# Performance work log

Hardware: AMD Instinct MI355X
Metric: run time of the kernel (lower is better)

Reference implementation:

```python
import math
import jax, jax.numpy as jnp
from jax import lax
import numpy as np

D_MODEL = 1024
BATCH = 4
SEQ = 8192
DEPTH = 2

GRID_W = 64
CTX_LEN = 256
HY_CH = 512
HY_ORDER = 2
HY_EMB = 33
HY_BANDS = (HY_EMB - 1) // 2
HY_FFN = 64
HY_SHORT = 3
HY_DECAY_MIN = math.log(100.0) / 1.5
HY_DECAY_MAX = math.log(100.0) / 0.3
NA_HEADS = 8
NA_HD = 64
NA_WIN_R = 8
NA_WIN_C = 16
NA_QCB = 16
NA_KCB = 32
MLA_HEADS = 8
MLA_Q_RANK = 384
MLA_KV_RANK = 256
MLA_NOPE = 64
MLA_ROPE = 32
MLA_V = 96
ROPE_THETA = 10000.0
Q_BLOCK = 128
FN_CH = 256
FN_GROUPS = 4
FN_GD = FN_CH // FN_GROUPS
D_FF = 4 * D_MODEL
N_EVEN = (DEPTH + 1) // 2
N_ODD = DEPTH // 2
ALPHA = (2.0 * DEPTH) ** 0.25
OUT_SCALE = (8.0 * DEPTH) ** -0.25
LN_EPS = 1e-5


def _norm_stats(x):
    xf = x.astype(jnp.float32)
    mu = jnp.mean(xf, -1, keepdims=True)
    var = jnp.mean(jnp.square(xf - mu), -1, keepdims=True)
    return (xf - mu) * lax.rsqrt(var + LN_EPS)


def _layer_norm(x, g, b):
    return (_norm_stats(x) * g + b).astype(x.dtype)


def _modulate(x, shift, scale):
    return (_norm_stats(x) * (1.0 + scale) + shift).astype(x.dtype)


def _rms_norm(x, g):
    xf = x.astype(jnp.float32)
    y = xf * lax.rsqrt(jnp.mean(jnp.square(xf), -1, keepdims=True) + LN_EPS)
    return (y * g).astype(x.dtype)


def _mlp(h, w1, w2):
    return jnp.square(jax.nn.relu(h @ w1)) @ w2


def _dense_attention(q, k, v, scale):
    s = jnp.einsum('bhqd,bhkd->bhqk', q, k).astype(jnp.float32) * scale
    p = jax.nn.softmax(s, axis=-1).astype(v.dtype)
    return jnp.einsum('bhqk,bhkd->bhqd', p, v)


def _short_conv(u, w):
    L = u.shape[1]
    up = jnp.pad(u, ((0, 0), (1, 1), (0, 0)))
    return up[:, :L] * w[0] + up[:, 1:L + 1] * w[1] + up[:, 2:] * w[2]


def _hyena_filters(L, w1, b1, freq, w2, b2, w3, log_decay):
    pos = jnp.arange(L, dtype=jnp.float32)
    t = pos / max(L - 1, 1)
    w = 2.0 * math.pi * pos / L
    f = jnp.linspace(1e-4, HY_BANDS - 1, HY_BANDS, dtype=jnp.float32)
    ang = w[:, None] * f[None, :]
    z = jnp.concatenate([t[:, None], jnp.cos(ang), -jnp.sin(ang)], -1).astype(w1.dtype)
    hid = jnp.sin(freq * (z @ w1 + b1))
    hid = jnp.sin(freq * (hid @ w2 + b2))
    h = hid @ w3
    decay = jnp.exp(-t[:, None] * jnp.exp(log_decay.astype(jnp.float32)))
    return h * decay.astype(h.dtype)


def _bidir_long_conv(z, h_fwd, h_bwd, skip):
    L = z.shape[1]
    filt = jnp.concatenate([h_fwd, jnp.zeros_like(h_fwd[:1]), h_bwd[:0:-1]], 0)
    zf = jnp.fft.rfft(z.astype(jnp.float32), n=2 * L, axis=1)
    hf = jnp.fft.rfft(filt.astype(jnp.float32), n=2 * L, axis=0)
    y = jnp.fft.irfft(zf * hf[None], n=2 * L, axis=1)[:, :L]
    return (y + z.astype(jnp.float32) * skip.astype(jnp.float32)).astype(z.dtype)


def _hyena(u, conv_w, w1, b1, freq, w2, b2, w3, log_decay, skip):
    L = u.shape[1]
    x1, x2, v = jnp.split(_short_conv(u, conv_w), 3, axis=-1)
    h = _hyena_filters(L, w1, b1, freq, w2, b2, w3, log_decay).reshape(L, HY_ORDER, 2, HY_CH)
    z = x1 * _bidir_long_conv(v, h[:, 0, 0], h[:, 0, 1], skip[0])
    return x2 * _bidir_long_conv(z, h[:, 1, 0], h[:, 1, 1], skip[1])


def _natten(q, k, v, kc, vc, rpb):
    B, L, _ = q.shape
    rows = L // GRID_W
    kr = min(NA_WIN_R, rows)
    shp = (B, rows, GRID_W, NA_HEADS, NA_HD)
    qg, kg, vg = q.reshape(shp), k.reshape(shp), v.reshape(shp)
    ncb = GRID_W // NA_QCB
    qcol = np.arange(GRID_W).reshape(ncb, NA_QCB)
    cs = np.clip(qcol - NA_WIN_C // 2, 0, GRID_W - NA_WIN_C)
    kb = np.clip(np.arange(ncb) * NA_QCB - NA_WIN_C // 2, 0, GRID_W - NA_KCB)
    kcol = kb[:, None] + np.arange(NA_KCB)[None, :]
    col_mask = (kcol[:, None, :] >= cs[..., None]) & (kcol[:, None, :] < cs[..., None] + NA_WIN_C)
    dc_idx = np.clip(kcol[:, None, :] - qcol[..., None] + NA_WIN_C - 1, 0, 2 * NA_WIN_C - 2)
    rpb_c = rpb[:, :, dc_idx]
    scale = NA_HD ** -0.5
    nlat = kr * NA_KCB

    def row_fn(r):
        rs = jnp.clip(r - kr // 2, 0, rows - kr)
        k_blk = lax.dynamic_slice_in_dim(kg, rs, kr, axis=1)[:, :, kcol]
        v_blk = lax.dynamic_slice_in_dim(vg, rs, kr, axis=1)[:, :, kcol]
        q_row = qg[:, r].reshape(B, ncb, NA_QCB, NA_HEADS, NA_HD)
        s_lat = jnp.einsum('bjqhd,brjkhd->bhjqrk', q_row, k_blk).astype(jnp.float32) * scale
        dr = rs + jnp.arange(kr) - r + NA_WIN_R - 1
        bias = jnp.take(rpb_c, dr, axis=1).transpose(0, 2, 3, 1, 4).astype(jnp.float32)
        s_lat = jnp.where(col_mask[:, :, None, :], s_lat + bias, -jnp.inf)
        s_lat = s_lat.reshape(B, NA_HEADS, ncb, NA_QCB, nlat)
        s_ctx = jnp.einsum('bjqhd,bkhd->bhjqk', q_row, kc).astype(jnp.float32) * scale
        p = jax.nn.softmax(jnp.concatenate([s_lat, s_ctx], -1), axis=-1).astype(v.dtype)
        p_lat = p[..., :nlat].reshape(B, NA_HEADS, ncb, NA_QCB, kr, NA_KCB)
        o = jnp.einsum('bhjqrk,brjkhd->bjqhd', p_lat, v_blk) + jnp.einsum('bhjqk,bkhd->bjqhd', p[..., nlat:], vc)
        return o.reshape(B, GRID_W, NA_HEADS * NA_HD)

    out = lax.map(row_fn, jnp.arange(rows))
    return out.transpose(1, 0, 2, 3).reshape(B, L, NA_HEADS * NA_HD)


def _mixer_ab(h, hc, need_ctx, w_in, w_out, conv_w, w1, b1, freq, w2, b2, w3, log_decay, skip, rpb):
    B, L, _ = h.shape
    Lc = hc.shape[1]
    n_hy = 3 * HY_CH
    na_w = NA_HEADS * NA_HD
    hy_args = (conv_w, w1, b1, freq, w2, b2, w3, log_decay, skip)
    u = h @ w_in
    q, k, v = jnp.split(u[..., n_hy:], 3, axis=-1)
    if need_ctx:
        uc = hc @ w_in
        kvc = uc[..., n_hy + na_w:]
    else:
        kvc = hc @ w_in[:, n_hy + na_w:]
    kc, vc = jnp.split(kvc, 2, axis=-1)
    kc = kc.reshape(B, Lc, NA_HEADS, NA_HD)
    vc = vc.reshape(B, Lc, NA_HEADS, NA_HD)
    y_hy = _hyena(u[..., :n_hy], *hy_args)
    y_na = _natten(q, k, v, kc, vc, rpb)
    yl = jnp.concatenate([y_hy, y_na], -1) @ w_out
    if not need_ctx:
        return yl, None
    qc = uc[..., n_hy:n_hy + na_w].reshape(B, Lc, NA_HEADS, NA_HD).transpose(0, 2, 1, 3)
    yc_na = _dense_attention(qc, kc.transpose(0, 2, 1, 3), vc.transpose(0, 2, 1, 3), NA_HD ** -0.5)
    yc_na = yc_na.transpose(0, 2, 1, 3).reshape(B, Lc, na_w)
    yc_hy = _hyena(uc[..., :n_hy], *hy_args)
    yc = jnp.concatenate([yc_hy, yc_na], -1) @ w_out
    return yl, yc


def _axial_rope_tables(L):
    t = jnp.arange(L, dtype=jnp.int32)
    rows = (t // GRID_W).astype(jnp.float32)
    cols = (t % GRID_W).astype(jnp.float32)
    half = MLA_ROPE // 2
    inv = ROPE_THETA ** (-jnp.arange(0, half, 2, dtype=jnp.float32) / half)
    ar = rows[:, None] * inv[None, :]
    ac = cols[:, None] * inv[None, :]
    ang = jnp.concatenate([ar, ar, ac, ac], -1)
    return jnp.cos(ang), jnp.sin(ang)


def _rotate(x, cos, sin):
    qd = MLA_ROPE // 4
    xf = x.astype(jnp.float32)
    a, b, c2, d = xf[..., :qd], xf[..., qd:2 * qd], xf[..., 2 * qd:3 * qd], xf[..., 3 * qd:]
    rot = jnp.concatenate([-b, a, -d, c2], -1)
    return (xf * cos + rot * sin).astype(x.dtype)


def _mla_q(cq, g, w_uq, rope):
    B, L, _ = cq.shape
    q = (_rms_norm(cq, g) @ w_uq).reshape(B, L, MLA_HEADS, MLA_NOPE + MLA_ROPE)
    q_nope, q_pe = q[..., :MLA_NOPE], q[..., MLA_NOPE:]
    if rope is not None:
        q_pe = _rotate(q_pe, *rope)
    return jnp.concatenate([q_nope, q_pe], -1).transpose(0, 2, 1, 3)


def _mla_kv(ckv, kpe, g, w_ukv, rope):
    B, L, _ = ckv.shape
    kv = (_rms_norm(ckv, g) @ w_ukv).reshape(B, L, MLA_HEADS, MLA_NOPE + MLA_V)
    k_nope, v = kv[..., :MLA_NOPE], kv[..., MLA_NOPE:]
    if rope is not None:
        kpe = _rotate(kpe, *rope)
    k_pe = jnp.broadcast_to(kpe[:, :, None, :], (B, L, MLA_HEADS, MLA_ROPE))
    k = jnp.concatenate([k_nope, k_pe], -1)
    return k.transpose(0, 2, 1, 3), v.transpose(0, 2, 1, 3)


def _mla_blocked_attention(q, k, v, kc, vc):
    B, H, L, dq = q.shape
    nb = L // Q_BLOCK
    scale = dq ** -0.5
    qb = q.reshape(B, H, nb, Q_BLOCK, dq).transpose(2, 0, 1, 3, 4)

    def block(qi):
        s = jnp.concatenate([jnp.einsum('bhqd,bhkd->bhqk', qi, k), jnp.einsum('bhqd,bhkd->bhqk', qi, kc)], -1)
        p = jax.nn.softmax(s.astype(jnp.float32) * scale, axis=-1).astype(v.dtype)
        return jnp.einsum('bhqk,bhkd->bhqd', p[..., :L], v) + jnp.einsum('bhqk,bhkd->bhqd', p[..., L:], vc)

    o = lax.map(block, qb)
    return o.transpose(1, 0, 3, 2, 4).reshape(B, L, H * MLA_V)


def _fnet(u, g, b):
    B, L, _ = u.shape
    ug = _layer_norm(u.reshape(B, L, FN_GROUPS, FN_GD), g.reshape(FN_GROUPS, FN_GD), b.reshape(FN_GROUPS, FN_GD))
    y = jnp.fft.fft2(ug.astype(jnp.float32), axes=(1, 3), norm='ortho').real
    return y.astype(u.dtype).reshape(B, L, FN_CH)


def _mixer_cd(h, hc, need_ctx, w_in, w_out, q_norm, w_uq, kv_norm, w_ukv, fn_g, fn_b):
    B, L, _ = h.shape
    Lc = hc.shape[1]
    o_kv = MLA_Q_RANK
    o_pe = o_kv + MLA_KV_RANK
    o_fn = o_pe + MLA_ROPE
    cos, sin = _axial_rope_tables(L)
    u = h @ w_in
    q = _mla_q(u[..., :o_kv], q_norm, w_uq, (cos[:, None, :], sin[:, None, :]))
    k, v = _mla_kv(u[..., o_kv:o_pe], u[..., o_pe:o_fn], kv_norm, w_ukv, (cos, sin))
    kvc = hc @ w_in[:, o_kv:o_fn]
    kc, vc = _mla_kv(kvc[..., :MLA_KV_RANK], kvc[..., MLA_KV_RANK:], kv_norm, w_ukv, None)
# ... rest of the reference not shown
```

## Files before the change

### kernel.hip

```cpp
#include <hip/hip_runtime.h>
#include <hip/hip_cooperative_groups.h>
#include <cstdio>
namespace cg = cooperative_groups;

#define DI __device__ __forceinline__
typedef unsigned short u16;
typedef unsigned int u32;
using bf16x8 = __attribute__((ext_vector_type(8))) short;
using f32x4 = __attribute__((ext_vector_type(4))) float;
using f32x16 = __attribute__((ext_vector_type(16))) float;
using U4 = __attribute__((ext_vector_type(4))) unsigned int;
using U2 = __attribute__((ext_vector_type(2))) unsigned int;
using F4 = __attribute__((ext_vector_type(4))) float;
#define mk4(a, b, c, d) (U4{(u32)(a), (u32)(b), (u32)(c), (u32)(d)})
#define mk2(a, b) (U2{(u32)(a), (u32)(b)})
#define mkf4(a, b, c, d) (F4{(a), (b), (c), (d)})

constexpr int NB = 4, SEQL = 8192, LC = 256;
constexpr int NLAT = NB * SEQL;
constexpr int NCTX = NB * LC;
constexpr int R = NLAT + NCTX;
constexpr int LT = SEQL + LC;
constexpr float ALPHA = 1.4142135623730951f;
constexpr float LN_EPS = 1e-5f;
// ... 22 lines not shown
constexpr size_t O_A1 = O_UQK;
constexpr size_t O_U1 = O_UQK;
constexpr size_t O_Q = O_U1 + (size_t)R * 1024 * 2;
constexpr size_t O_KB = O_Q + (size_t)NLAT * 768 * 2;
constexpr size_t O_VT1 = O_KB + 32ull * LT * 96 * 2;
constexpr size_t O_XT = O_VT1 + 32ull * LT * 96 * 2;
constexpr size_t O_Y1 = O_D;
constexpr size_t WS_NEED = O_A1 + (size_t)R * 4096 * 2;
constexpr size_t O_BAR = (WS_NEED + 255) & ~(size_t)255;
static_assert(O_BAR + 256 <= 536870912ull, "ws too large");
static_assert(O_TLAT + 2ull * 512 * 16384 * 2 <= WS_NEED, "l0 region");
static_assert(O_XT + 1024ull * 16384 * 2 <= WS_NEED, "l1 region");

constexpr int SMEM_BYTES = 73728 + 1024;

struct Params {
  const float *x, *c, *ctx, *c_ctx, *mod_w, *mod_b, *ln_g, *ln_b, *mlp_w1, *mlp_w2, *ab_w_in, *ab_w_out, *hy_conv_w,
      *hy_w1, *hy_b1, *hy_freq, *hy_w2, *hy_b2, *hy_w3, *hy_log_decay, *hy_skip, *na_rpb, *cd_w_in, *cd_w_out,
      *mla_q_norm, *mla_w_uq, *mla_kv_norm, *mla_w_ukv, *fn_g, *fn_b;
  float* out;
  char* ws;
};

DI int tidx() { int t = __builtin_amdgcn_workitem_id_x(); asm volatile("" : "+v"(t)); return t; }
DI int bidx() { int b = __builtin_amdgcn_workgroup_id_x(); asm volatile("" : "+s"(b)); return b; }
DI char* wsp(const Params& p) { char* w = p.ws; asm volatile("" : "+s"(w)); return w; }

DI u32 pack2(float a, float b) { u32 r; asm("v_cvt_pk_bf16_f32 %0, %1, %2" : "=v"(r) : "v"(a), "v"(b)); return r; }
DI u16 f2bf(float x) { return (u16)pack2(x, 0.f); }
DI float bf2f(u16 h) { return __uint_as_float(((u32)h) << 16); }
DI float wave_sum(float v) {
#pragma unroll
  for (int o = 32; o >= 1; o >>= 1) v += __shfl_xor(v, o);
  return v;
}
DI f32x4 mfma16(bf16x8 a, bf16x8 b, f32x4 c) { return __builtin_amdgcn_mfma_f32_16x16x32_bf16(a, b, c, 0, 0, 0); }
DI f32x16 mfma32(bf16x8 a, bf16x8 b, f32x16 c) { return __builtin_amdgcn_mfma_f32_32x32x16_bf16(a, b, c, 0, 0, 0); }

DI const float* modp(const Params& p, int l, int bidx) { return (const float*)(wsp(p) + O_MOD) + ((size_t)l * 5 + bidx) * 6144; }
DI int bidx_of(int m) { return m < NLAT ? (m >> 13) : 4; }
DI void bs_of(int m, int& b, int& s) {
  if (m < NLAT) { b = m >> 13; s = m & 8191; }
  else { int t = m - NLAT; b = t >> 8; s = SEQL + (t & 255); }
}

constexpr int BK = 64, LROW = BK + 8;
constexpr int STAGE_U16 = 2 * 128 * LROW;

// ... 92 lines not shown
    *(U4*)(d) = r0; *(U4*)(d + 32 * LROW) = r1; *(U4*)(d + 64 * LROW) = r2; *(U4*)(d + 96 * LROW) = r3;
  }
};

template <bool SWAP>
DI void gemm_compute(f32x4 (&acc)[4][4], const u16* sA, const u16* sB, int wm, int wn, int r16, int g) {
#pragma unroll
  for (int ks = 0; ks < 2; ++ks) {
    bf16x8 a[4], b[4];
#pragma unroll
    for (int i = 0; i < 4; ++i) a[i] = *(const bf16x8*)(sA + (wm * 64 + i * 16 + r16) * LROW + ks * 32 + g * 8);
#pragma unroll
    for (int j = 0; j < 4; ++j) b[j] = *(const bf16x8*)(sB + (wn * 64 + j * 16 + r16) * LROW + ks * 32 + g * 8);
#pragma unroll
    for (int i = 0; i < 4; ++i)
#pragma unroll
      for (int j = 0; j < 4; ++j) {
        if (SWAP) acc[i][j] = mfma16(b[j], a[i], acc[i][j]);
        else acc[i][j] = mfma16(a[i], b[j], acc[i][j]);
      }
  }
}

template <bool SWAP, class AL, class EP>
DI void gemm_tile(AL& al0, const u16* __restrict__ Bt, int ldb, int K, int m0, int n0, EP& ep, char* smem) {
  const int tid = tidx(), lane = tid & 63, w = tid >> 6, wm = w >> 1, wn = w & 1, r16 = lane & 15, g = lane >> 4;
  u16* sbase = (u16*)smem;
  f32x4 acc[4][4];
#pragma unroll
  for (int i = 0; i < 4; ++i)
#pragma unroll
    for (int j = 0; j < 4; ++j) acc[i][j] = f32x4{0.f, 0.f, 0.f, 0.f};
  AL al1 = al0;
  BLoadRow bl0, bl1; bl0.B = Bt; bl0.ldb = ldb; bl1.B = Bt; bl1.ldb = ldb;
  const int nk = K / BK;
  al0.fetch(m0, 0, tid); bl0.fetch(n0, 0, tid);
  al1.fetch(m0, BK, tid); bl1.fetch(n0, BK, tid);
  __syncthreads();
  al0.commit(sbase, tid); bl0.commit(sbase + 128 * LROW, tid);
  __syncthreads();
  u16* const sA0 = sbase; u16* const sB0 = sbase + 128 * LROW;
  u16* const sA1 = sbase + STAGE_U16; u16* const sB1 = sA1 + 128 * LROW;
  for (int kt = 0; kt < nk; kt += 2) {
    if (kt + 2 < nk) { al0.fetch(m0, (kt + 2) * BK, tid); bl0.fetch(n0, (kt + 2) * BK, tid); }
    gemm_compute<SWAP>(acc, sA0, sB0, wm, wn, r16, g);
    al1.commit(sA1, tid); bl1.commit(sB1, tid);
    __syncthreads();
    if (kt + 3 < nk) { al1.fetch(m0, (kt + 3) * BK, tid); bl1.fetch(n0, (kt + 3) * BK, tid); }
    gemm_compute<SWAP>(acc, sA1, sB1, wm, wn, r16, g);
    if (kt + 2 < nk) { al0.commit(sA0, tid); bl0.commit(sB0, tid); }
    __syncthreads();
  }
#pragma unroll
  for (int i = 0; i < 4; ++i)
#pragma unroll
    for (int j = 0; j < 4; ++j) {
      if (SWAP) ep.apply_t(m0 + wm * 64 + i * 16 + r16, n0 + wn * 64 + j * 16 + g * 4, acc[i][j]);
      else ep.apply(m0 + wm * 64 + i * 16 + g * 4, n0 + wn * 64 + j * 16 + r16, acc[i][j]);
    }
}

struct EpWin0 {
  u16 *uhyT, *uqk, *vT;
  DI void apply_t(int m, int nb, f32x4 v) { *(U2*)(uqk + (size_t)m * 1024 + (nb - 1536)) = mk2(pack2(v[0], v[1]), pack2(v[2], v[3])); }
  DI void apply(int mb, int n, f32x4 v) {
    int b, s; bs_of(mb, b, s);
    if (n < 1536) {
      U2 o = mk2(pack2(v[0], v[1]), pack2(v[2], v[3]));
      *(U2*)(uhyT + ((size_t)(b * 1536 + n)) * LT + s) = o;
    } else if (n < 2560) {
#pragma unroll
      for (int r = 0; r < 4; ++r) uqk[(size_t)(mb + r) * 1024 + (n - 1536)] = f2bf(v[r]);
    } else {
      U2 o = mk2(pack2(v[0], v[1]), pack2(v[2], v[3]));
      *(U2*)(vT + ((size_t)(b * 512 + (n - 2560))) * LT + s) = o;
    }
  }
};
struct EpResid {
  const float* xlat; const float* xctx; float* S; const float* mod; int goff;
  DI void apply_t(int m, int nb, f32x4 v) {
// ... 225 lines not shown
      if (pp == 0) val = (dir == 0) ? (val + skipv) : 0.f;
      st[pos * 256 + tid] = f2bf(val);
    }
    __syncthreads();
#pragma unroll 1
    for (int k = 0; k < 32; ++k) {
      int cl = (tid >> 5) + 8 * k, pos = tid & 31, colw = cc * 256 + cl, pp = p0 + pos;
      int conv2 = colw >> 10, dir2 = (colw >> 9) & 1, c2 = colw & 511;
      u16 v = st[pos * 256 + cl];
      u16* dstp = Tg + (size_t)(conv2 * 512 + c2) * TgLen;
      if (dir2 == 0) dstp[Lf - pp] = v;
      else if (pp > 0) dstp[Lf + pp] = v;
      else dstp[0] = 0;
    }
    __syncthreads();
  }
}

constexpr int NT_TR = 768 + 256 + 1024 + 1024 + 1024 + 1024 + 256 + 256 + 72 + 80;
constexpr int N_PREP = NT_TR + 48 + 256 + 8;

DI void phase_prep(const Params& p, char* smem) {
  char* ws = wsp(p);
  for (int it = bidx(); it < N_PREP; it += gridDim.x) {
    __syncthreads();
    int t = it;
    if (t < NT_TR) {
      const float* src; int K, N, Nv; u16* dst; const float* gk = nullptr;
      if (t < 768) { src = p.ab_w_in; K = 1024; N = 3072; Nv = 3072; dst = (u16*)(ws + O_WT_ABIN); }
      else if ((t -= 768) < 256) { src = p.ab_w_out; K = 1024; N = 1024; Nv = 1024; dst = (u16*)(ws + O_WT_ABOUT); }
      else if ((t -= 256) < 2048) { int l = t >> 10; t &= 1023; src = p.mlp_w1 + (size_t)l * 1024 * 4096; K = 1024; N = 4096; Nv = 4096; dst = (u16*)(ws + O_WT_W1) + (size_t)l * 4096 * 1024; }
      else if ((t -= 2048) < 2048) { int l = t >> 10; t &= 1023; src = p.mlp_w2 + (size_t)l * 1024 * 4096; K = 4096; N = 1024; Nv = 1024; dst = (u16*)(ws + O_WT_W2) + (size_t)l * 4096 * 1024; }
      else if ((t -= 2048) < 256) { src = p.cd_w_in; K = 1024; N = 1024; Nv = 928; dst = (u16*)(ws + O_WT_CDIN); }
      else if ((t -= 256) < 256) { src = p.cd_w_out; K = 1024; N = 1024; Nv = 1024; dst = (u16*)(ws + O_WT_CDOUT); }
      else if ((t -= 256) < 72) { src = p.mla_w_uq; K = 384; N = 768; Nv = 768; dst = (u16*)(ws + O_WT_UQ); gk = p.mla_q_norm; }
      else { t -= 72; src = p.mla_w_ukv; K = 256; N = 1280; Nv = 1280; dst = (u16*)(ws + O_WT_UKV); gk = p.mla_kv_norm; }
      tr_tile(src, K, N, Nv, dst, gk, t, smem);
      continue;
    }
    t -= NT_TR;
    if (t < 48) { mod_item(p, t, smem); continue; }
    t -= 48;
    int Lf = SEQL; u16* Tg = (u16*)(ws + O_TLAT);
    if (t >= 256) { t -= 256; Lf = LC; Tg = (u16*)(ws + O_TCTX); }
    filt_item(p, smem, Lf, t * 32, Tg);
  }
}

template <bool FROM_IN, bool AFFINE, bool MOD>
DI void phase_ln(const Params& p, int nrows, const float* g, const float* bb, float* dst, bool dst_is_S, int lmod, int shoff,
                 int scoff) {
  const int lane = tidx() & 63, wv = tidx() >> 6;
  const int gw = bidx() * 4 + wv, nw = gridDim.x * 4;
  float* S = (float*)(wsp(p) + O_S);
  u16* hbuf = (u16*)(wsp(p) + O_HBUF);
  for (int m = gw; m < nrows; m += nw) {
    const float* src;
    if (FROM_IN) src = (m < NLAT) ? p.x + (size_t)m * 1024 : p.ctx + (size_t)(m - NLAT) * 1024;
    else src = S + (size_t)m * 1024;
    float v[16];
#pragma unroll
    for (int i = 0; i < 4; ++i) {
      F4 q = *(const F4*)(src + i * 256 + lane * 4);
      v[4 * i] = q.x; v[4 * i + 1] = q.y; v[4 * i + 2] = q.z; v[4 * i + 3] = q.w;
    }
    if (AFFINE) {
      float s = 0.f;
#pragma unroll
      for (int i = 0; i < 16; ++i) s += v[i];
      float mu = wave_sum(s) * (1.f / 1024.f);
      float q2 = 0.f;
#pragma unroll
      for (int i = 0; i < 16; ++i) { float d = v[i] - mu; q2 += d * d; }
      float rstd = rsqrtf(wave_sum(q2) * (1.f / 1024.f) + LN_EPS);
      float* drow = dst_is_S ? (S + (size_t)m * 1024) : (dst + (size_t)m * 1024);
#pragma unroll
// ... 204 lines not shown
        float bias = rpb[dr * 31 + dc];
        a[q] = valid ? (a[q] * 0.125f + bias) * LOG2E : NEG;
      }
    } else {
#pragma unroll
      for (int q = 0; q < 4; ++q) a[q] = a[q] * (0.125f * LOG2E);
    }
    S[nt] = a;
  }
  float mx[4], sm[4];
#pragma unroll
  for (int q = 0; q < 4; ++q) {
    float m = NEG;
#pragma unroll
    for (int nt = 0; nt < 32; ++nt) m = fmaxf(m, S[nt][q]);
    m = fmaxf(m, __shfl_xor(m, 1)); m = fmaxf(m, __shfl_xor(m, 2)); m = fmaxf(m, __shfl_xor(m, 4)); m = fmaxf(m, __shfl_xor(m, 8));
    mx[q] = m; sm[q] = 0.f;
  }
#pragma unroll
  for (int nt = 0; nt < 32; ++nt) {
    if (nt < 16 && !lat) continue;
#pragma unroll
    for (int q = 0; q < 4; ++q) {
      float pv = exp2f(S[nt][q] - mx[q]);
      u16 pb = f2bf(pv);
      sm[q] += bf2f(pb);
      Pw[(4 * g + q) * 520 + 16 * nt + r16] = pb;
    }
  }
#pragma unroll
  for (int q = 0; q < 4; ++q) {
    float s = sm[q];
    s += __shfl_xor(s, 1); s += __shfl_xor(s, 2); s += __shfl_xor(s, 4); s += __shfl_xor(s, 8);
    sm[q] = 1.f / s;
  }
  __syncthreads();
  f32x4 O[4];
#pragma unroll
  for (int nt = 0; nt < 4; ++nt) O[nt] = f32x4{0.f, 0.f, 0.f, 0.f};
#pragma unroll
  for (int ks = 0; ks < 16; ++ks) {
    if (ks < 8 && !lat) continue;
    bf16x8 pa = *(const bf16x8*)(Pw + r16 * 520 + 32 * ks + 8 * g);
    size_t vcol = ks < 8 ? (size_t)(rs + ks) * 64 + kb + 8 * g : (size_t)SEQL + 32 * (ks - 8) + 8 * g;
#pragma unroll
    for (int nt = 0; nt < 4; ++nt) {
      bf16x8 vb = *(const bf16x8*)(vT + ((size_t)(b * 512 + h * 64 + 16 * nt + r16)) * LT + vcol);
// ... 52 lines not shown
    const u16* sK = sb + (kt & 1) * MLA_STAGE;
    const u16* sV = sK + 64 * SK_ROW;
    if (kt + 1 < NKT) MLA_FETCH(kt + 1);
    f32x16 S[2];
#pragma unroll
    for (int mt = 0; mt < 2; ++mt) {
      f32x16 a;
#pragma unroll
      for (int i = 0; i < 16; ++i) a[i] = 0.f;
#pragma unroll
      for (int ks = 0; ks < 6; ++ks) {
        bf16x8 kf = *(const bf16x8*)(sK + (32 * mt + c32) * SK_ROW + 16 * ks + 8 * h2);
        a = mfma32(kf, qf[ks], a);
      }
      S[mt] = a;
    }
    float mx = -1e30f;
#pragma unroll
    for (int mt = 0; mt < 2; ++mt)
#pragma unroll
      for (int i = 0; i < 16; ++i) mx = fmaxf(mx, S[mt][i]);
    mx = fmaxf(mx, __shfl_xor(mx, 32));
    float mnew = fmaxf(mrun, mx);
    float alpha = exp2f(mrun - mnew);
    mrun = mnew;
    float ps = 0.f;
    bf16x8 pf[4];
#pragma unroll
    for (int mt = 0; mt < 2; ++mt)
#pragma unroll
      for (int s = 0; s < 2; ++s) {
        float e[8];
#pragma unroll
        for (int jj = 0; jj < 8; ++jj) { e[jj] = exp2f(S[mt][8 * s + jj] - mnew); ps += e[jj]; }
        U4 q = mk4(pack2(e[0], e[1]), pack2(e[2], e[3]), pack2(e[4], e[5]), pack2(e[6], e[7]));
        pf[mt * 2 + s] = __builtin_bit_cast(bf16x8, q);
      }
    lrun = lrun * alpha + ps;
#pragma unroll
    for (int d = 0; d < 3; ++d)
#pragma unroll
      for (int i = 0; i < 16; ++i) O[d][i] *= alpha;
#pragma unroll
    for (int kk = 0; kk < 4; ++kk) {
      int keybase = 16 * kk + 4 * h2;
#pragma unroll
      for (int d = 0; d < 3; ++d) {
        const u16* vp = sV + (32 * d + c32) * SV_ROW + keybase;
        U2 lo = *(const U2*)(vp), hi = *(const U2*)(vp + 8);
        U4 q = mk4(lo.x, lo.y, hi.x, hi.y);
        O[d] = mfma32(__builtin_bit_cast(bf16x8, q), pf[kk], O[d]);
      }
    }
    if (kt + 1 < NKT) MLA_COMMIT(sb + ((kt + 1) & 1) * MLA_STAGE);
    __syncthreads();
  }
  float l = lrun + __shfl_xor(lrun, 32);
  float inv = 1.f / l;
#pragma unroll
  for (int d = 0; d < 3; ++d)
#pragma unroll
    for (int i4 = 0; i4 < 4; ++i4) {
      int dd = 32 * d + 8 * i4 + 4 * h2;
      U2 o = mk2(pack2(O[d][4 * i4] * inv, O[d][4 * i4 + 1] * inv), pack2(O[d][4 * i4 + 2] * inv, O[d][4 * i4 + 3] * inv));
      *(U2*)(Y1 + (size_t)qrow * 1024 + h * 96 + dd) = o;
// ... 78 lines not shown
  }
  __syncthreads();
}

#ifndef REP_MLA
#define REP_MLA 1
#endif
#ifndef REP_TOEP
#define REP_TOEP 1
#endif
#ifndef REP_MLP1
#define REP_MLP1 1
#endif
#ifndef REP_NAT
#define REP_NAT 1
#endif
#ifndef REP_FNG
#define REP_FNG 1
#endif
#ifndef REP_WIN
#define REP_WIN 1
#endif

__global__ void __launch_bounds__(256, 2) mega(Params p) {
  cg::grid_group grid = cg::this_grid();
  __shared__ __attribute__((aligned(16))) char smem[SMEM_BYTES];
  char* ws = wsp(p);
  const int nblk = gridDim.x, bid = bidx();
  float* S = (float*)(ws + O_S);
  u16* hbuf = (u16*)(ws + O_HBUF);
  unsigned* barp = (unsigned*)(ws + O_BAR);
  unsigned bar_target = 0;
#define SYNC() gbar(barp, bar_target, (unsigned)nblk)

  phase_prep(p, smem);
  grid.sync();
  phase_ln<true, false, true>(p, R, nullptr, nullptr, nullptr, false, 0, 0, 1024);
  SYNC();

  for (int l = 0; l < 2; ++l) {
    const int rows = (l == 0) ? R : NLAT;
    const float* mod = modp(p, l, 0);
    if (l == 0) {
      {
        ALoadRow al; al.A = hbuf; al.lda = 1024;
        EpWin0 ep; ep.uhyT = (u16*)(ws + O_UHYT); ep.uqk = (u16*)(ws + O_UQK); ep.vT = (u16*)(ws + O_VT0);
        const int ntile = (R / 128) * 24;
        for (int rep = 0; rep < REP_WIN; ++rep) for (int t = bid; t < ntile; t += nblk) {
          int nt = t % 24;
          if (nt >= 12 && nt < 20) gemm_tile<true>(al, (const u16*)(ws + O_WT_ABIN), 1024, 1024, (t / 24) * 128, nt * 128, ep, smem);
          else gemm_tile<false>(al, (const u16*)(ws + O_WT_ABIN), 1024, 1024, (t / 24) * 128, nt * 128, ep, smem);
        }
      }
      SYNC();
      {
        const int n_toep = 1024, n_na = 4096, n_nac = 128, n_tc = 512;
        for (int it = bid; it < n_toep + n_na + n_nac + n_tc; it += nblk) {
          __syncthreads();
          int t = it;
          if (t < n_toep) { for (int rep = 0; rep < REP_TOEP; ++rep) { __syncthreads(); toep_item(p, smem, 0, t >> 1, t & 1); } continue; }
          t -= n_toep;
          u16* Pw = (u16*)smem + (tidx() >> 6) * (16 * 520);
          if (t < n_na) { int b = t >> 10, r = (t >> 3) & 127, h = t & 7; for (int rep = 0; rep < REP_NAT; ++rep) { __syncthreads(); natten_wave(p, Pw, b, h, true, r, tidx() >> 6, 0); } continue; }
          t -= n_na;
          if (t < n_nac) { int b = t >> 5, h = (t >> 2) & 7, q4 = t & 3; natten_wave(p, Pw, b, h, false, 0, 0, q4 * 4 + (tidx() >> 6)); continue; }
          t -= n_nac;
          toep_ctx_item(p, smem, 0, t);
        }
      }
      SYNC();
      {
        for (int it = bid; it < 1024 + 512; it += nblk) {
          __syncthreads();
          if (it < 1024) { for (int rep = 0; rep < REP_TOEP; ++rep) { __syncthreads(); toep_item(p, smem, 1, it >> 1, it & 1); } }
          else toep_ctx_item(p, smem, 1, it - 1024);
        }
      }
      SYNC();
      {
        ALoadMix al; al.YT = (const u16*)(ws + O_YHYT); al.YN = (const u16*)(ws + O_YNA);
        EpResid ep; ep.xlat = p.x; ep.xctx = p.ctx; ep.S = S; ep.mod = mod; ep.goff = 2048;
        const int ntile = (R / 128) * 8;
        for (int t = bid; t < ntile; t += nblk) gemm_tile<true>(al, (const u16*)(ws + O_WT_ABOUT), 1024, 1024, (t / 8) * 128, (t % 8) * 128, ep, smem);
      }
      SYNC();
    } else {
      {
        ALoadRow al; al.A = hbuf; al.lda = 1024;
        EpPlain ep; ep.dst = (u16*)(ws + O_U1); ep.ld = 1024;
        const int ntile = (R / 128) * 8;
        for (int t = bid; t < ntile; t += nblk) gemm_tile<true>(al, (const u16*)(ws + O_WT_CDIN), 1024, 1024, (t / 8) * 128, (t % 8) * 128, ep, smem);
      }
      SYNC();
      {
        const int n_q = (NLAT / 128) * 6, n_kv = (R / 128) * 10, n_kpe = R / 64, n_f1 = NLAT / 64;
        float* srow = (float*)(smem + 73728);
        const u16* u1 = (const u16*)(ws + O_U1);
        for (int it = bid; it < n_q + n_kv + n_kpe + n_f1; it += nblk) {
          __syncthreads();
          int t = it;
          if (t < n_q) {
            int m0 = (t / 6) * 128, n0 = (t % 6) * 128;
            rms_rows(u1, 1024, 384, m0, srow);
            ALoadRow al; al.A = u1; al.lda = 1024;
            EpQ ep; ep.q = (u16*)(ws + O_Q); ep.srow = srow; ep.m0 = m0;
            gemm_tile<true>(al, (const u16*)(ws + O_WT_UQ), 384, 384, m0, n0, ep, smem);
            continue;
          }
          t -= n_q;
          if (t < n_kv) {
            int m0 = (t / 10) * 128, n0 = (t % 10) * 128;
            rms_rows(u1 + 384, 1024, 256, m0, srow);
            ALoadRow al; al.A = u1 + 384; al.lda = 1024;
            EpKV ep; ep.kb = (u16*)(ws + O_KB); ep.vT = (u16*)(ws + O_VT1); ep.srow = srow; ep.m0 = m0;
            gemm_tile<false>(al, (const u16*)(ws + O_WT_UKV), 256, 256, m0, n0, ep, smem);
            continue;
          }
          t -= n_kv;
          if (t < n_kpe) { kpe_item(p, t); continue; }
          t -= n_kpe;
          fnet1_item(p, smem, t);
        }
      }
      SYNC();
      {
        const int n_mla = 2048, n_fn = 512;
        for (int it = bid; it < n_mla + n_fn; it += nblk) {
          __syncthreads();
          if (it < n_mla) { int b = it >> 9, h = (it >> 6) & 7, qb = it & 63; for (int rep = 0; rep < REP_MLA; ++rep) { __syncthreads(); mla_item(p, smem, b, h, qb); } continue; }
          int t = it - n_mla;
          ALoadDFT al;
          EpFnet ep; ep.y1 = (u16*)(ws + O_Y1);
          for (int rep = 0; rep < REP_FNG; ++rep) gemm_tile<true>(al, (const u16*)(ws + O_XT), 16384, 16384, (t >> 3) * 128, (t & 7) * 128, ep, smem);
        }
      }
      SYNC();
      {
        ALoadRow al; al.A = (const u16*)(ws + O_Y1); al.lda = 1024;
        EpResid ep; ep.xlat = S; ep.xctx = S + (size_t)NLAT * 1024; ep.S = S; ep.mod = mod; ep.goff = 2048;
        const int ntile = (NLAT / 128) * 8;
        for (int t = bid; t < ntile; t += nblk) gemm_tile<true>(al, (const u16*)(ws + O_WT_CDOUT), 1024, 1024, (t / 8) * 128, (t % 8) * 128, ep, smem);
      }
      SYNC();
    }
    phase_ln<false, true, true>(p, rows, p.ln_g + (size_t)(l * 2 + 0) * 1024, p.ln_b + (size_t)(l * 2 + 0) * 1024, nullptr, true, l, 3072, 4096);
    SYNC();
    {
      ALoadRow al; al.A = hbuf; al.lda = 1024;
      EpRelu2 ep; ep.a1 = (u16*)(ws + O_A1);
      const int ntile = (rows / 128) * 32;
      const u16* W = (const u16*)(ws + O_WT_W1) + (size_t)l * 4096 * 1024;
      for (int rep = 0; rep < REP_MLP1; ++rep) for (int t = bid; t < ntile; t += nblk) gemm_tile<true>(al, W, 1024, 1024, (t / 32) * 128, (t % 32) * 128, ep, smem);
    }
    SYNC();
    {
      ALoadRow al; al.A = (const u16*)(ws + O_A1); al.lda = 4096;
      EpResid ep; ep.xlat = S; ep.xctx = S + (size_t)NLAT * 1024; ep.S = S; ep.mod = mod; ep.goff = 5120;
      const int ntile = (rows / 128) * 8;
      const u16* W = (const u16*)(ws + O_WT_W2) + (size_t)l * 4096 * 1024;
      for (int t = bid; t < ntile; t += nblk) gemm_tile<true>(al, W, 4096, 4096, (t / 8) * 128, (t % 8) * 128, ep, smem);
    }
    SYNC();
    if (l == 0) phase_ln<false, true, true>(p, R, p.ln_g + 1024, p.ln_b + 1024, nullptr, true, 1, 0, 1024);
    else phase_ln<false, true, false>(p, NLAT, p.ln_g + 3 * 1024, p.ln_b + 3 * 1024, p.out, false, 0, 0, 0);
    if (l == 0) SYNC();
  }
}

extern "C" void kernel_launch(void* const* d_in, const int* in_sizes, int n_in, void* d_out, int out_size, void* d_ws,
                              size_t ws_size, hipStream_t stream) {
  static int grid_blocks = 0;
  if (!grid_blocks) {
    int dev = 0, cus = 0, per_cu = 0;
    hipGetDevice(&dev);
    hipDeviceGetAttribute(&cus, hipDeviceAttributeMultiprocessorCount, dev);
    hipOccupancyMaxActiveBlocksPerMultiprocessor(&per_cu, mega, 256, 0);
    if (per_cu > 2) per_cu = 2;
    if (per_cu < 1) per_cu = 1;
    grid_blocks = cus * per_cu;
  }
  Params p{};
  const float** f = (const float**)&p;
  for (int i = 0; i < 30; ++i) f[i] = (const float*)d_in[i];
  p.out = (float*)d_out;
  p.ws = (char*)d_ws;
  hipMemsetAsync((char*)d_ws + O_BAR, 0, 256, stream);
  void* args[] = {&p};
  hipError_t e = hipLaunchCooperativeKernel((void*)mega, dim3(grid_blocks), dim3(256), args, 0, stream);
  if (e != hipSuccess) fprintf(stderr, "cooperative launch failed: %s (grid %d)\n", hipGetErrorString(e), grid_blocks);
}
```

Before: 7.742 ms.

## Merge block pairs into 512-thread blocks and use 256x256 GEMM tiles for large GEMMs

The persistent cooperative kernel now launches one 512-thread block per CU instead of two 256-thread blocks. Each half acts as a virtual block with its own shared-memory slice, so the non-GEMM phases keep their old work split. The large latent-row GEMMs switch to a new 256x256 tile that uses the whole block and both LDS slices, giving more operand reuse per loaded element. Context rows are handled separately with the old 128x128 tiles. It also adds hardware exp2 intrinsics, skips the attention rescale when alpha is 1, and removes the REP loops. The risk is higher register pressure from the 8x4 accumulator at 512 threads and a tail-load imbalance from the coarser tiles.

```diff
diff --git a/kernel.hip b/kernel.hip
--- a/kernel.hip
+++ b/kernel.hip
@@ -68,8 +68,12 @@
   char* ws;
 };
 
-DI int tidx() { int t = __builtin_amdgcn_workitem_id_x(); asm volatile("" : "+v"(t)); return t; }
-DI int bidx() { int b = __builtin_amdgcn_workgroup_id_x(); asm volatile("" : "+s"(b)); return b; }
+DI int tidx() { int t = __builtin_amdgcn_workitem_id_x() & 255; asm volatile("" : "+v"(t)); return t; }
+DI int tid512() { int t = __builtin_amdgcn_workitem_id_x(); asm volatile("" : "+v"(t)); return t; }
+DI int halfx() { return __builtin_amdgcn_readfirstlane(__builtin_amdgcn_workitem_id_x() >> 8); }
+DI int bidx() { int b = __builtin_amdgcn_workgroup_id_x() * 2 + halfx(); asm volatile("" : "+s"(b)); return b; }
+DI int rbidx() { int b = __builtin_amdgcn_workgroup_id_x(); asm volatile("" : "+s"(b)); return b; }
+#define NVB ((int)gridDim.x * 2)
 DI char* wsp(const Params& p) { char* w = p.ws; asm volatile("" : "+s"(w)); return w; }
 
 DI u32 pack2(float a, float b) { u32 r; asm("v_cvt_pk_bf16_f32 %0, %1, %2" : "=v"(r) : "v"(a), "v"(b)); return r; }
@@ -208,7 +212,7 @@
   }
 }
 
-template <bool SWAP, class AL, class EP>
+template <bool SWAP, class AL, class EP, int VAR = 0>
 DI void gemm_tile(AL& al0, const u16* __restrict__ Bt, int ldb, int K, int m0, int n0, EP& ep, char* smem) {
   const int tid = tidx(), lane = tid & 63, w = tid >> 6, wm = w >> 1, wn = w & 1, r16 = lane & 15, g = lane >> 4;
   u16* sbase = (u16*)smem;
@@ -228,21 +232,122 @@
   u16* const sA0 = sbase; u16* const sB0 = sbase + 128 * LROW;
   u16* const sA1 = sbase + STAGE_U16; u16* const sB1 = sA1 + 128 * LROW;
   for (int kt = 0; kt < nk; kt += 2) {
-    if (kt + 2 < nk) { al0.fetch(m0, (kt + 2) * BK, tid); bl0.fetch(n0, (kt + 2) * BK, tid); }
-    gemm_compute<SWAP>(acc, sA0, sB0, wm, wn, r16, g);
+    if (VAR != 1) { int k2 = (kt + 2 < nk ? kt + 2 : nk - 2) * BK; al0.fetch(m0, k2, tid); bl0.fetch(n0, k2, tid); }
+    __builtin_amdgcn_sched_barrier(0);
+    if (VAR != 2) gemm_compute<SWAP>(acc, sA0, sB0, wm, wn, r16, g);
     al1.commit(sA1, tid); bl1.commit(sB1, tid);
     __syncthreads();
-    if (kt + 3 < nk) { al1.fetch(m0, (kt + 3) * BK, tid); bl1.fetch(n0, (kt + 3) * BK, tid); }
-    gemm_compute<SWAP>(acc, sA1, sB1, wm, wn, r16, g);
-    if (kt + 2 < nk) { al0.commit(sA0, tid); bl0.commit(sB0, tid); }
+    if (VAR != 1) { int k3 = (kt + 3 < nk ? kt + 3 : nk - 1) * BK; al1.fetch(m0, k3, tid); bl1.fetch(n0, k3, tid); }
+    __builtin_amdgcn_sched_barrier(0);
+    if (VAR != 2) gemm_compute<SWAP>(acc, sA1, sB1, wm, wn, r16, g);
+    al0.commit(sA0, tid); bl0.commit(sB0, tid);
     __syncthreads();
   }
 #pragma unroll
   for (int i = 0; i < 4; ++i)
 #pragma unroll
     for (int j = 0; j < 4; ++j) {
-      if (SWAP) ep.apply_t(m0 + wm * 64 + i * 16 + r16, n0 + wn * 64 + j * 16 + g * 4, acc[i][j]);
+      if (VAR == 3) { if (acc[i][j][0] == 1.2345f) ep.apply_t(m0, n0, acc[i][j]); }
+      else if (SWAP) ep.apply_t(m0 + wm * 64 + i * 16 + r16, n0 + wn * 64 + j * 16 + g * 4, acc[i][j]);
       else ep.apply(m0 + wm * 64 + i * 16 + g * 4, n0 + wn * 64 + j * 16 + r16, acc[i][j]);
+    }
+}
+
+struct LoadRowB {
+  const u16* A; int lda; U4 r0, r1, r2, r3;
+  DI void fetch(int m0, int k0, int tid) {
+    const u16* base = A + (size_t)(m0 + (tid >> 3)) * lda + k0 + (tid & 7) * 8;
+    r0 = *(const U4*)(base);
+    r1 = *(const U4*)(base + (size_t)64 * lda);
+    r2 = *(const U4*)(base + (size_t)128 * lda);
+    r3 = *(const U4*)(base + (size_t)192 * lda);
+  }
+  DI void commit(u16* sA, int tid) {
+    u16* d = sA + (tid >> 3) * LROW + (tid & 7) * 8;
+    *(U4*)(d) = r0; *(U4*)(d + 64 * LROW) = r1; *(U4*)(d + 128 * LROW) = r2; *(U4*)(d + 192 * LROW) = r3;
+  }
+};
+struct ALoadMixB {
+  const u16* YT; const u16* YN; U4 r0, r1, r2, r3; bool tr;
+  DI void fetch(int m0, int k0, int tid) {
+    tr = (k0 < 512);
+    if (tr) {
+      int b, s; bs_of(m0, b, s);
+      const u16* base = YT + ((size_t)(b * 512 + k0 + (tid >> 5))) * LT + s + (tid & 31) * 8;
+      r0 = *(const U4*)(base);
+      r1 = *(const U4*)(base + (size_t)16 * LT);
+      r2 = *(const U4*)(base + (size_t)32 * LT);
+      r3 = *(const U4*)(base + (size_t)48 * LT);
+    } else {
+      const u16* base = YN + (size_t)(m0 + (tid >> 3)) * 512 + (k0 - 512) + (tid & 7) * 8;
+      r0 = *(const U4*)(base);
+      r1 = *(const U4*)(base + (size_t)64 * 512);
+      r2 = *(const U4*)(base + (size_t)128 * 512);
+      r3 = *(const U4*)(base + (size_t)192 * 512);
+    }
+  }
+  DI void commit(u16* sA, int tid) {
+    if (tr) {
+      u16* d = sA + ((tid & 31) * 8) * LROW + (tid >> 5);
+      ALoadMix::scat(d, r0); ALoadMix::scat(d + 16, r1); ALoadMix::scat(d + 32, r2); ALoadMix::scat(d + 48, r3);
+    } else {
+      u16* d = sA + (tid >> 3) * LROW + (tid & 7) * 8;
+      *(U4*)(d) = r0; *(U4*)(d + 64 * LROW) = r1; *(U4*)(d + 128 * LROW) = r2; *(U4*)(d + 192 * LROW) = r3;
+    }
+  }
+};
+
+template <bool SWAP, class AL, class EP>
+DI void gemm_big(AL& al, const u16* __restrict__ Bt, int ldb, int K, int m0, int n0, EP& ep, char* smem_all) {
+  const int tid = tid512(), lane = tid & 63, w = tid >> 6, wm = w >> 2, wn = w & 3, r16 = lane & 15, g = lane >> 4;
+  u16* sbase = (u16*)smem_all;
+  constexpr int STG = 2 * 256 * LROW;
+  f32x4 acc[8][4];
+#pragma unroll
+  for (int i = 0; i < 8; ++i)
+#pragma unroll
+    for (int j = 0; j < 4; ++j) acc[i][j] = f32x4{0.f, 0.f, 0.f, 0.f};
+  LoadRowB bl; bl.A = Bt; bl.lda = ldb;
+  const int nk = K / BK;
+  al.fetch(m0, 0, tid); bl.fetch(n0, 0, tid);
+  __syncthreads();
+  al.commit(sbase, tid); bl.commit(sbase + 256 * LROW, tid);
+  __syncthreads();
+  for (int kt = 0; kt < nk; ++kt) {
+    const u16* sA = sbase + (kt & 1) * STG;
+    const u16* sB = sA + 256 * LROW;
+    { int kn = (kt + 1 < nk ? kt + 1 : kt) * BK; al.fetch(m0, kn, tid); bl.fetch(n0, kn, tid); }
+    __builtin_amdgcn_sched_barrier(0);
+#pragma unroll
+    for (int ks = 0; ks < 2; ++ks) {
+      bf16x8 b[4];
+#pragma unroll
+      for (int j = 0; j < 4; ++j) b[j] = *(const bf16x8*)(sB + (wn * 64 + j * 16 + r16) * LROW + ks * 32 + g * 8);
+#pragma unroll
+      for (int ih = 0; ih < 2; ++ih) {
+        bf16x8 a[4];
+#pragma unroll
+        for (int i = 0; i < 4; ++i) a[i] = *(const bf16x8*)(sA + (wm * 128 + (ih * 4 + i) * 16 + r16) * LROW + ks * 32 + g * 8);
+#pragma unroll
+        for (int i = 0; i < 4; ++i)
+#pragma unroll
+          for (int j = 0; j < 4; ++j) {
+            if (SWAP) acc[ih * 4 + i][j] = mfma16(b[j], a[i], acc[ih * 4 + i][j]);
+            else acc[ih * 4 + i][j] = mfma16(a[i], b[j], acc[ih * 4 + i][j]);
+          }
+        __builtin_amdgcn_sched_barrier(0);
+      }
+    }
+    u16* nA = sbase + ((kt + 1) & 1) * STG;
+    al.commit(nA, tid); bl.commit(nA + 256 * LROW, tid);
+    __syncthreads();
+  }
+#pragma unroll
+  for (int i = 0; i < 8; ++i)
+#pragma unroll
+    for (int j = 0; j < 4; ++j) {
+      if (SWAP) ep.apply_t(m0 + wm * 128 + i * 16 + r16, n0 + wn * 64 + j * 16 + g * 4, acc[i][j]);
+      else ep.apply(m0 + wm * 128 + i * 16 + g * 4, n0 + wn * 64 + j * 16 + r16, acc[i][j]);
     }
 }
 
@@ -514,7 +619,7 @@
 
 DI void phase_prep(const Params& p, char* smem) {
   char* ws = wsp(p);
-  for (int it = bidx(); it < N_PREP; it += gridDim.x) {
+  for (int it = bidx(); it < N_PREP; it += NVB) {
     __syncthreads();
     int t = it;
     if (t < NT_TR) {
@@ -543,7 +648,7 @@
 DI void phase_ln(const Params& p, int nrows, const float* g, const float* bb, float* dst, bool dst_is_S, int lmod, int shoff,
                  int scoff) {
   const int lane = tidx() & 63, wv = tidx() >> 6;
-  const int gw = bidx() * 4 + wv, nw = gridDim.x * 4;
+  const int gw = bidx() * 4 + wv, nw = NVB * 4;
   float* S = (float*)(wsp(p) + O_S);
   u16* hbuf = (u16*)(wsp(p) + O_HBUF);
   for (int m = gw; m < nrows; m += nw) {
@@ -794,7 +899,7 @@
     if (nt < 16 && !lat) continue;
 #pragma unroll
     for (int q = 0; q < 4; ++q) {
-      float pv = exp2f(S[nt][q] - mx[q]);
+      float pv = __builtin_amdgcn_exp2f(S[nt][q] - mx[q]);
       u16 pb = f2bf(pv);
       sm[q] += bf2f(pb);
       Pw[(4 * g + q) * 520 + 16 * nt + r16] = pb;
@@ -893,7 +998,7 @@
       for (int i = 0; i < 16; ++i) mx = fmaxf(mx, S[mt][i]);
     mx = fmaxf(mx, __shfl_xor(mx, 32));
     float mnew = fmaxf(mrun, mx);
-    float alpha = exp2f(mrun - mnew);
+    float alpha = __builtin_amdgcn_exp2f(mrun - mnew);
     mrun = mnew;
     float ps = 0.f;
     bf16x8 pf[4];
@@ -903,15 +1008,17 @@
       for (int s = 0; s < 2; ++s) {
         float e[8];
 #pragma unroll
-        for (int jj = 0; jj < 8; ++jj) { e[jj] = exp2f(S[mt][8 * s + jj] - mnew); ps += e[jj]; }
+        for (int jj = 0; jj < 8; ++jj) { e[jj] = __builtin_amdgcn_exp2f(S[mt][8 * s + jj] - mnew); ps += e[jj]; }
         U4 q = mk4(pack2(e[0], e[1]), pack2(e[2], e[3]), pack2(e[4], e[5]), pack2(e[6], e[7]));
         pf[mt * 2 + s] = __builtin_bit_cast(bf16x8, q);
       }
     lrun = lrun * alpha + ps;
-#pragma unroll
-    for (int d = 0; d < 3; ++d)
-#pragma unroll
-      for (int i = 0; i < 16; ++i) O[d][i] *= alpha;
+    if (__any(alpha != 1.f)) {
+#pragma unroll
+      for (int d = 0; d < 3; ++d)
+#pragma unroll
+        for (int i = 0; i < 16; ++i) O[d][i] *= alpha;
+    }
 #pragma unroll
     for (int kk = 0; kk < 4; ++kk) {
       int keybase = 16 * kk + 4 * h2;
@@ -1036,16 +1143,18 @@
 #define REP_WIN 1
 #endif
 
-__global__ void __launch_bounds__(256, 2) mega(Params p) {
+__global__ void __launch_bounds__(512, 2) mega(Params p) {
   cg::grid_group grid = cg::this_grid();
-  __shared__ __attribute__((aligned(16))) char smem[SMEM_BYTES];
+  __shared__ __attribute__((aligned(16))) char smem_all[2 * SMEM_BYTES];
+  char* smem = smem_all + halfx() * SMEM_BYTES;
   char* ws = wsp(p);
-  const int nblk = gridDim.x, bid = bidx();
+  const int nblk = NVB, bid = bidx();
+  const int rnblk = gridDim.x, rbid = rbidx();
   float* S = (float*)(ws + O_S);
   u16* hbuf = (u16*)(ws + O_HBUF);
   unsigned* barp = (unsigned*)(ws + O_BAR);
   unsigned bar_target = 0;
-#define SYNC() gbar(barp, bar_target, (unsigned)nblk)
+#define SYNC() gbar(barp, bar_target, (unsigned)rnblk)
 
   phase_prep(p, smem);
   grid.sync();
@@ -1057,13 +1166,23 @@
     const float* mod = modp(p, l, 0);
     if (l == 0) {
       {
-        ALoadRow al; al.A = hbuf; al.lda = 1024;
         EpWin0 ep; ep.uhyT = (u16*)(ws + O_UHYT); ep.uqk = (u16*)(ws + O_UQK); ep.vT = (u16*)(ws + O_VT0);
-        const int ntile = (R / 128) * 24;
-        for (int rep = 0; rep < REP_WIN; ++rep) for (int t = bid; t < ntile; t += nblk) {
-          int nt = t % 24;
-          if (nt >= 12 && nt < 20) gemm_tile<true>(al, (const u16*)(ws + O_WT_ABIN), 1024, 1024, (t / 24) * 128, nt * 128, ep, smem);
-          else gemm_tile<false>(al, (const u16*)(ws + O_WT_ABIN), 1024, 1024, (t / 24) * 128, nt * 128, ep, smem);
+        const u16* W = (const u16*)(ws + O_WT_ABIN);
+        {
+          LoadRowB al; al.A = hbuf; al.lda = 1024;
+          for (int t = rbid; t < 128 * 12; t += rnblk) {
+            int nt = t % 12;
+            if (nt >= 6 && nt < 10) gemm_big<true>(al, W, 1024, 1024, (t / 12) * 256, nt * 256, ep, smem_all);
+            else gemm_big<false>(al, W, 1024, 1024, (t / 12) * 256, nt * 256, ep, smem_all);
+          }
+        }
+        {
+          ALoadRow al; al.A = hbuf; al.lda = 1024;
+          for (int t = bid; t < 8 * 24; t += nblk) {
+            int nt = t % 24;
+            if (nt >= 12 && nt < 20) gemm_tile<true>(al, W, 1024, 1024, NLAT + (t / 24) * 128, nt * 128, ep, smem);
+            else gemm_tile<false>(al, W, 1024, 1024, NLAT + (t / 24) * 128, nt * 128, ep, smem);
+          }
         }
       }
       SYNC();
@@ -1072,10 +1191,10 @@
         for (int it = bid; it < n_toep + n_na + n_nac + n_tc; it += nblk) {
           __syncthreads();
           int t = it;
-          if (t < n_toep) { for (int rep = 0; rep < REP_TOEP; ++rep) { __syncthreads(); toep_item(p, smem, 0, t >> 1, t & 1); } continue; }
+          if (t < n_toep) { toep_item(p, smem, 0, t >> 1, t & 1); continue; }
           t -= n_toep;
           u16* Pw = (u16*)smem + (tidx() >> 6) * (16 * 520);
-          if (t < n_na) { int b = t >> 10, r = (t >> 3) & 127, h = t & 7; for (int rep = 0; rep < REP_NAT; ++rep) { __syncthreads(); natten_wave(p, Pw, b, h, true, r, tidx() >> 6, 0); } continue; }
+          if (t < n_na) { int b = t >> 10, r = (t >> 3) & 127, h = t & 7; natten_wave(p, Pw, b, h, true, r, tidx() >> 6, 0); continue; }
           t -= n_na;
           if (t < n_nac) { int b = t >> 5, h = (t >> 2) & 7, q4 = t & 3; natten_wave(p, Pw, b, h, false, 0, 0, q4 * 4 + (tidx() >> 6)); continue; }
           t -= n_nac;
@@ -1086,24 +1205,36 @@
       {
         for (int it = bid; it < 1024 + 512; it += nblk) {
           __syncthreads();
-          if (it < 1024) { for (int rep = 0; rep < REP_TOEP; ++rep) { __syncthreads(); toep_item(p, smem, 1, it >> 1, it & 1); } }
+          if (it < 1024) toep_item(p, smem, 1, it >> 1, it & 1);
           else toep_ctx_item(p, smem, 1, it - 1024);
         }
       }
       SYNC();
       {
-        ALoadMix al; al.YT = (const u16*)(ws + O_YHYT); al.YN = (const u16*)(ws + O_YNA);
         EpResid ep; ep.xlat = p.x; ep.xctx = p.ctx; ep.S = S; ep.mod = mod; ep.goff = 2048;
-        const int ntile = (R / 128) * 8;
-        for (int t = bid; t < ntile; t += nblk) gemm_tile<true>(al, (const u16*)(ws + O_WT_ABOUT), 1024, 1024, (t / 8) * 128, (t % 8) * 128, ep, smem);
+        const u16* W = (const u16*)(ws + O_WT_ABOUT);
+        {
+          ALoadMixB al; al.YT = (const u16*)(ws + O_YHYT); al.YN = (const u16*)(ws + O_YNA);
+          for (int t = rbid; t < 128 * 4; t += rnblk) gemm_big<true>(al, W, 1024, 1024, (t / 4) * 256, (t % 4) * 256, ep, smem_all);
+        }
+        {
+          ALoadMix al; al.YT = (const u16*)(ws + O_YHYT); al.YN = (const u16*)(ws + O_YNA);
+          for (int t = bid; t < 8 * 8; t += nblk) gemm_tile<true>(al, W, 1024, 1024, NLAT + (t / 8) * 128, (t % 8) * 128, ep, smem);
+        }
       }
       SYNC();
     } else {
       {
-        ALoadRow al; al.A = hbuf; al.lda = 1024;
         EpPlain ep; ep.dst = (u16*)(ws + O_U1); ep.ld = 1024;
-        const int ntile = (R / 128) * 8;
-        for (int t = bid; t < ntile; t += nblk) gemm_tile<true>(al, (const u16*)(ws + O_WT_CDIN), 1024, 1024, (t / 8) * 128, (t % 8) * 128, ep, smem);
+        const u16* W = (const u16*)(ws + O_WT_CDIN);
+        {
+          LoadRowB al; al.A = hbuf; al.lda = 1024;
+          for (int t = rbid; t < 128 * 4; t += rnblk) gemm_big<true>(al, W, 1024, 1024, (t / 4) * 256, (t % 4) * 256, ep, smem_all);
+        }
+        {
+          ALoadRow al; al.A = hbuf; al.lda = 1024;
+          for (int t = bid; t < 8 * 8; t += nblk) gemm_tile<true>(al, W, 1024, 1024, NLAT + (t / 8) * 128, (t % 8) * 128, ep, smem);
+        }
       }
       SYNC();
       {
@@ -1141,38 +1272,47 @@
         const int n_mla = 2048, n_fn = 512;
         for (int it = bid; it < n_mla + n_fn; it += nblk) {
           __syncthreads();
-          if (it < n_mla) { int b = it >> 9, h = (it >> 6) & 7, qb = it & 63; for (int rep = 0; rep < REP_MLA; ++rep) { __syncthreads(); mla_item(p, smem, b, h, qb); } continue; }
+          if (it < n_mla) { int b = it >> 9, h = (it >> 6) & 7, qb = it & 63; mla_item(p, smem, b, h, qb); continue; }
           int t = it - n_mla;
           ALoadDFT al;
           EpFnet ep; ep.y1 = (u16*)(ws + O_Y1);
-          for (int rep = 0; rep < REP_FNG; ++rep) gemm_tile<true>(al, (const u16*)(ws + O_XT), 16384, 16384, (t >> 3) * 128, (t & 7) * 128, ep, smem);
+          gemm_tile<true>(al, (const u16*)(ws + O_XT), 16384, 16384, (t >> 3) * 128, (t & 7) * 128, ep, smem);
         }
       }
       SYNC();
       {
-        ALoadRow al; al.A = (const u16*)(ws + O_Y1); al.lda = 1024;
+        LoadRowB al; al.A = (const u16*)(ws + O_Y1); al.lda = 1024;
         EpResid ep; ep.xlat = S; ep.xctx = S + (size_t)NLAT * 1024; ep.S = S; ep.mod = mod; ep.goff = 2048;
-        const int ntile = (NLAT / 128) * 8;
-        for (int t = bid; t < ntile; t += nblk) gemm_tile<true>(al, (const u16*)(ws + O_WT_CDOUT), 1024, 1024, (t / 8) * 128, (t % 8) * 128, ep, smem);
+        for (int t = rbid; t < 128 * 4; t += rnblk) gemm_big<true>(al, (const u16*)(ws + O_WT_CDOUT), 1024, 1024, (t / 4) * 256, (t % 4) * 256, ep, smem_all);
       }
       SYNC();
     }
     phase_ln<false, true, true>(p, rows, p.ln_g + (size_t)(l * 2 + 0) * 1024, p.ln_b + (size_t)(l * 2 + 0) * 1024, nullptr, true, l, 3072, 4096);
     SYNC();
     {
-      ALoadRow al; al.A = hbuf; al.lda = 1024;
       EpRelu2 ep; ep.a1 = (u16*)(ws + O_A1);
-      const int ntile = (rows / 128) * 32;
       const u16* W = (const u16*)(ws + O_WT_W1) + (size_t)l * 4096 * 1024;
-      for (int rep = 0; rep < REP_MLP1; ++rep) for (int t = bid; t < ntile; t += nblk) gemm_tile<true>(al, W, 1024, 1024, (t / 32) * 128, (t % 32) * 128, ep, smem);
+      {
+        LoadRowB al; al.A = hbuf; al.lda = 1024;
+        for (int t = rbid; t < 128 * 16; t += rnblk) gemm_big<true>(al, W, 1024, 1024, (t / 16) * 256, (t % 16) * 256, ep, smem_all);
+      }
+      if (l == 0) {
+        ALoadRow al; al.A = hbuf; al.lda = 1024;
+        for (int t = bid; t < 8 * 32; t += nblk) gemm_tile<true>(al, W, 1024, 1024, NLAT + (t / 32) * 128, (t % 32) * 128, ep, smem);
+      }
     }
     SYNC();
     {
-      ALoadRow al; al.A = (const u16*)(ws + O_A1); al.lda = 4096;
       EpResid ep; ep.xlat = S; ep.xctx = S + (size_t)NLAT * 1024; ep.S = S; ep.mod = mod; ep.goff = 5120;
-      const int ntile = (rows / 128) * 8;
       const u16* W = (const u16*)(ws + O_WT_W2) + (size_t)l * 4096 * 1024;
-      for (int t = bid; t < ntile; t += nblk) gemm_tile<true>(al, W, 4096, 4096, (t / 8) * 128, (t % 8) * 128, ep, smem);
+      {
+        LoadRowB al; al.A = (const u16*)(ws + O_A1); al.lda = 4096;
+        for (int t = rbid; t < 128 * 4; t += rnblk) gemm_big<true>(al, W, 4096, 4096, (t / 4) * 256, (t % 4) * 256, ep, smem_all);
+      }
+      if (l == 0) {
+        ALoadRow al; al.A = (const u16*)(ws + O_A1); al.lda = 4096;
+        for (int t = bid; t < 8 * 8; t += nblk) gemm_tile<true>(al, W, 4096, 4096, NLAT + (t / 8) * 128, (t % 8) * 128, ep, smem);
+      }
     }
     SYNC();
     if (l == 0) phase_ln<false, true, true>(p, R, p.ln_g + 1024, p.ln_b + 1024, nullptr, true, 1, 0, 1024);
@@ -1188,8 +1328,8 @@
     int dev = 0, cus = 0, per_cu = 0;
     hipGetDevice(&dev);
     hipDeviceGetAttribute(&cus, hipDeviceAttributeMultiprocessorCount, dev);
-    hipOccupancyMaxActiveBlocksPerMultiprocessor(&per_cu, mega, 256, 0);
-    if (per_cu > 2) per_cu = 2;
+    hipOccupancyMaxActiveBlocksPerMultiprocessor(&per_cu, mega, 512, 0);
+    if (per_cu > 1) per_cu = 1;
     if (per_cu < 1) per_cu = 1;
     grid_blocks = cus * per_cu;
   }
@@ -1200,6 +1340,6 @@
   p.ws = (char*)d_ws;
   hipMemsetAsync((char*)d_ws + O_BAR, 0, 256, stream);
   void* args[] = {&p};
-  hipError_t e = hipLaunchCooperativeKernel((void*)mega, dim3(grid_blocks), dim3(256), args, 0, stream);
+  hipError_t e = hipLaunchCooperativeKernel((void*)mega, dim3(grid_blocks), dim3(512), args, 0, stream);
   if (e != hipSuccess) fprintf(stderr, "cooperative launch failed: %s (grid %d)\n", hipGetErrorString(e), grid_blocks);
 }
```

After: 7.011 ms. 9.4% less time.
